# Kernel optimization log

Hardware: AMD Instinct MI355X
Metric: run time of the kernel (lower is better)

## Reference

```python
import math
import jax
import jax.numpy as jnp
from jax import lax
import numpy as np

D_MODEL = 1024
BATCH = 1
SEQ = 16384
DEPTH = 2
DEC_BATCH = 16
DEC_SEQ = 16
PAST_LEN = 4096

CHUNK = 64
D_MIX = 1024
HEAD_DIM = 64
A_HEADS = 8
A_PREV_CHUNKS = 8
REL_CLIP = 128
B_WIDTH = 256
CONV_WIDTH = 3
C_HEADS = 4
C_QK_DIM = 32
C_V_DIM = 64
C_WIDTH = 256
ROPE_DIMS = 8
ROPE_THETA = 500000.0
Q_BLOCK = 128
NORM_EPS = 1e-6
SUBLN_EPS = 1e-5
SPLITS = (512, 512, 512, 512, 256, 256, 256, 256, 256, 256, 256, 256)
D_IN_PROJ = 4096


def rmsnorm(x, g, eps=NORM_EPS):
    xf = x.astype(jnp.float32)
    y = xf * lax.rsqrt(jnp.mean(xf * xf, axis=-1, keepdims=True) + eps)
    return (y * g.astype(jnp.float32)).astype(x.dtype)


def split_projection(h, w_in):
    z = jnp.einsum('bsd,de->bse', h, w_in)
    bounds = np.cumsum(np.array(SPLITS))[:-1].tolist()
    return jnp.split(z, bounds, axis=-1)


def partial_rope(x, pos):
    half = ROPE_DIMS // 2
    inv_freq = ROPE_THETA ** (-jnp.arange(half, dtype=jnp.float32) * (2.0 / ROPE_DIMS))
    ang = pos.astype(jnp.float32)[:, None] * inv_freq[None, :]
    cos = jnp.cos(ang)[:, None, None, :]
    sin = jnp.sin(ang)[:, None, None, :]
    xr = x[..., :ROPE_DIMS].astype(jnp.float32)
    x1, x2 = xr[..., :half], xr[..., half:]
    rot = jnp.concatenate([x1 * cos - x2 * sin, x2 * cos + x1 * sin], axis=-1).astype(x.dtype)
    return jnp.concatenate([rot, x[..., ROPE_DIMS:]], axis=-1)


def rel_bias_lookup(table, dist):
    idx = jnp.clip(dist, -REL_CLIP, REL_CLIP) + REL_CLIP
    return table.astype(jnp.float32)[:, idx]


def band_attention_prompt(q, k, v, rel_bias):
    B, S, H, Dh = q.shape
    nc = S // CHUNK
    band = (A_PREV_CHUNKS + 1) * CHUNK
    pad = ((0, 0), (A_PREV_CHUNKS * CHUNK, 0), (0, 0), (0, 0))
    kp = jnp.pad(k, pad).reshape(B, nc + A_PREV_CHUNKS, CHUNK, H, Dh)
    vp = jnp.pad(v, pad).reshape(B, nc + A_PREV_CHUNKS, CHUNK, H, Dh)
    kb = jnp.concatenate([kp[:, j:j + nc] for j in range(A_PREV_CHUNKS + 1)], axis=2)
    vb = jnp.concatenate([vp[:, j:j + nc] for j in range(A_PREV_CHUNKS + 1)], axis=2)
    qc = q.reshape(B, nc, CHUNK, H, Dh)
    s = jnp.einsum('bcqhd,bckhd->bchqk', qc, kb).astype(jnp.float32) * (Dh ** -0.5)
    r = jnp.arange(band)
    dist = jnp.arange(CHUNK)[:, None] + A_PREV_CHUNKS * CHUNK - r[None, :]
    s = s + rel_bias_lookup(rel_bias, dist)[None, None]
    key_pos = jnp.arange(nc)[:, None] * CHUNK - A_PREV_CHUNKS * CHUNK + r[None, :]
    s = jnp.where((key_pos >= 0)[None, :, None, None, :], s, -jnp.inf)
    p = jax.nn.softmax(s, axis=-1).astype(v.dtype)
    o = jnp.einsum('bchqk,bckhd->bcqhd', p, vb)
    return o.reshape(B, S, H * Dh)


def band_attention_sample(q, k, v, cache_k, cache_v, rel_bias):
    B, T, H, Dh = q.shape
    W = cache_k.shape[1]
    kk = jnp.concatenate([cache_k, k], axis=1)
    vv = jnp.concatenate([cache_v, v], axis=1)
    s = jnp.einsum('bqhd,bkhd->bhqk', q, kk).astype(jnp.float32) * (Dh ** -0.5)
    dist = jnp.arange(T)[:, None] + W - jnp.arange(W + T)[None, :]
    s = s + rel_bias_lookup(rel_bias, dist)[None]
    p = jax.nn.softmax(s, axis=-1).astype(v.dtype)
    o = jnp.einsum('bhqk,bkhd->bqhd', p, vv)
    return o.reshape(B, T, H * Dh)


def causal_conv(up, w, T):
    out = up[:, 0:T] * w[0]
    for j in range(1, CONV_WIDTH):
        out = out + up[:, j:j + T] * w[j]
    return out


def diff_lambda(lq1, lk1, lq2, lk2, lam_init):
    f = lambda a: a.astype(jnp.float32)
    return jnp.exp(jnp.sum(f(lq1) * f(lk1))) - jnp.exp(jnp.sum(f(lq2) * f(lk2))) + lam_init


def diff_combine(s, lam, v):
    p = jax.nn.softmax(s, axis=-1)
    a = p[:, :, 0] - lam * p[:, :, 1]
    return jnp.einsum('bhqk,bkhe->bqhe', a.astype(v.dtype), v)


def diff_attention_prompt(q, k, v, lam):
    B, S, H, _, d = q.shape
    nb = S // Q_BLOCK
    q_blocks = jnp.moveaxis(q.reshape(B, nb, Q_BLOCK, H, 2, d), 1, 0)
    key_chunk = jnp.arange(S) // CHUNK

    def one_block(args):
        qb, bi = args
        q_chunk = (bi * Q_BLOCK + jnp.arange(Q_BLOCK)) // CHUNK
        s = jnp.einsum('bqhmd,bkhmd->bhmqk', qb, k).astype(jnp.float32) * (d ** -0.5)
        s = jnp.where((key_chunk[None, :] <= q_chunk[:, None])[None, None, None], s, -jnp.inf)
        return diff_combine(s, lam, v)

    o = lax.map(one_block, (q_blocks, jnp.arange(nb)))
    return jnp.moveaxis(o, 0, 1).reshape(B, S, H, -1)


def diff_attention_sample(q, k, v, cache_k, cache_v, lam):
    d = q.shape[-1]
    kk = jnp.concatenate([cache_k, k], axis=1)
    vv = jnp.concatenate([cache_v, v], axis=1)
    s = jnp.einsum('bqhmd,bkhmd->bhmqk', q, kk).astype(jnp.float32) * (d ** -0.5)
    return diff_combine(s, lam, vv)


def merge_branches(o_a, a_g, o_b, b_g, o_c, c_g, w_out):
    y = jnp.concatenate([o_a * jax.nn.silu(a_g), o_b * jax.nn.silu(b_g), o_c * jax.nn.silu(c_g)], axis=-1)
    return jnp.einsum('bse,ed->bsd', y, w_out)


def prompt_layer(x, g, w_in, w_out, rel_bias, conv_w, subln_g, lam, lam_init):
    B, S, _ = x.shape
    h = rmsnorm(x, g)
    a_q, a_k, a_v, a_g, b_b, b_c, b_h, b_g, c_q, c_k, c_v, c_g = split_projection(h, w_in)
    k = a_k.reshape(B, S, A_HEADS, HEAD_DIM)
    v = a_v.reshape(B, S, A_HEADS, HEAD_DIM)
    o_a = band_attention_prompt(a_q.reshape(B, S, A_HEADS, HEAD_DIM), k, v, rel_bias)
    keep = min(A_PREV_CHUNKS * CHUNK, S)
    up = jnp.pad(b_c * b_h, ((0, 0), (CONV_WIDTH - 1, 0), (0, 0)))
    o_b = b_b * causal_conv(up, conv_w, S)
    pos = jnp.arange(S)
    cq = partial_rope(c_q.reshape(B, S, C_HEADS, 2, C_QK_DIM), pos)
    ck = partial_rope(c_k.reshape(B, S, C_HEADS, 2, C_QK_DIM), pos)
    cv = c_v.reshape(B, S, C_HEADS, C_V_DIM)
    o = diff_attention_prompt(cq, ck, cv, lam)
    o_c = (rmsnorm(o, subln_g, SUBLN_EPS) * (1.0 - lam_init)).reshape(B, S, C_WIDTH)
    y = x + merge_branches(o_a, a_g, o_b, b_g, o_c, c_g, w_out)
    return y, (k[:, S - keep:], v[:, S - keep:], up[:, -(CONV_WIDTH - 1):], ck, cv)


def sample_layer(x, ca_k, ca_v, c_conv, cc_k, cc_v, g, w_in, w_out, rel_bias, conv_w, subln_g, lam, lam_init):
    B, T, _ = x.shape
    past = cc_k.shape[1]
    h = rmsnorm(x, g)
    a_q, a_k, a_v, a_g, b_b, b_c, b_h, b_g, c_q, c_k, c_v, c_g = split_projection(h, w_in)
    k = a_k.reshape(B, T, A_HEADS, HEAD_DIM)
    v = a_v.reshape(B, T, A_HEADS, HEAD_DIM)
    o_a = band_attention_sample(a_q.reshape(B, T, A_HEADS, HEAD_DIM), k, v, ca_k, ca_v, rel_bias)
    up = jnp.concatenate([c_conv, b_c * b_h], axis=1)
    o_b = b_b * causal_conv(up, conv_w, T)
    pos = past + jnp.arange(T)
    cq = partial_rope(c_q.reshape(B, T, C_HEADS, 2, C_QK_DIM), pos)
    ck = partial_rope(c_k.reshape(B, T, C_HEADS, 2, C_QK_DIM), pos)
    cv = c_v.reshape(B, T, C_HEADS, C_V_DIM)
    o = diff_attention_sample(cq, ck, cv, cc_k, cc_v, lam)
    o_c = (rmsnorm(o, subln_g, SUBLN_EPS) * (1.0 - lam_init)).reshape(B, T, C_WIDTH)
    y = x + merge_branches(o_a, a_g, o_b, b_g, o_c, c_g, w_out)
    return y, (k, v, up[:, -(CONV_WIDTH - 1):], ck, cv)


def setup_inputs(seed: int = 0) -> dict:
    key = jax.random.key(seed)
    ks = jax.random.split(key, 20)
    a_win = min(A_PREV_CHUNKS * CHUNK, PAST_LEN)

    def nrm(k, shape, scale=1.0):
        return scale * jax.random.normal(k, shape, dtype=jnp.float32)

    return {
        'x_prompt': nrm(ks[0], (BATCH, SEQ, D_MODEL)),
        'x_sample': nrm(ks[1], (DEC_BATCH, DEC_SEQ, D_MODEL)),
        'cache_a_k': nrm(ks[2], (DEPTH, DEC_BATCH, a_win, A_HEADS, HEAD_DIM)),
        'cache_a_v': nrm(ks[3], (DEPTH, DEC_BATCH, a_win, A_HEADS, HEAD_DIM)),
        'state_conv': nrm(ks[4], (DEPTH, DEC_BATCH, CONV_WIDTH - 1, B_WIDTH)),
        'cache_c_k': nrm(ks[5], (DEPTH, DEC_BATCH, PAST_LEN, C_HEADS, 2, C_QK_DIM)),
        'cache_c_v': nrm(ks[6], (DEPTH, DEC_BATCH, PAST_LEN, C_HEADS, C_V_DIM)),
        'norm_g': 1.0 + nrm(ks[7], (DEPTH, D_MODEL), 0.05),
        'w_in': nrm(ks[8], (DEPTH, D_MODEL, D_IN_PROJ), D_MODEL ** -0.5),
        'w_out': nrm(ks[9], (DEPTH, D_MIX, D_MODEL), D_MIX ** -0.5),
        'rel_bias': nrm(ks[10], (DEPTH, A_HEADS, 2 * REL_CLIP + 1), 0.2),
        'conv_w': nrm(ks[11], (DEPTH, CONV_WIDTH, B_WIDTH), CONV_WIDTH ** -0.5),
        'lam_q1': nrm(ks[12], (DEPTH, C_QK_DIM), 0.1),
        'lam_k1': nrm(ks[13], (DEPTH, C_QK_DIM), 0.1),
        'lam_q2': nrm(ks[14], (DEPTH, C_QK_DIM), 0.1),
        'lam_k2': nrm(ks[15], (DEPTH, C_QK_DIM), 0.1),
        'subln_g': 1.0 + nrm(ks[16], (DEPTH, C_V_DIM), 0.05),
        'final_g': 1.0 + nrm(ks[17], (D_MODEL,), 0.05),
    }


def reference(x_prompt, x_sample, cache_a_k, cache_a_v, state_conv, cache_c_k, cache_c_v,
              norm_g, w_in, w_out, rel_bias, conv_w, lam_q1, lam_k1, lam_q2, lam_k2, subln_g, final_g):
    xp, xs = x_prompt, x_sample
    p_ak, p_av, p_conv, p_ck, p_cv = [], [], [], [], []
    s_ak, s_av, s_conv, s_ck, s_cv = [], [], [], [], []
    for l in range(DEPTH):
        lam_init = 0.8 - 0.6 * math.exp(-0.3 * l)
        lam = diff_lambda(lam_q1[l], lam_k1[l], lam_q2[l], lam_k2[l], lam_init)
        xp, (ak, av, cs, ck, cv) = prompt_layer(xp, norm_g[l], w_in[l], w_out[l], rel_bias[l],
                                                conv_w[l], subln_g[l], lam, lam_init)
        p_ak.append(ak); p_av.append(av); p_conv.append(cs); p_ck.append(ck); p_cv.append(cv)
        xs, (ak, av, cs, ck, cv) = sample_layer(xs, cache_a_k[l], cache_a_v[l], state_conv[l],
                                                cache_c_k[l], cache_c_v[l], norm_g[l], w_in[l], w_out[l],
                                                rel_bias[l], conv_w[l], subln_g[l], lam, lam_init)
        s_ak.append(ak); s_av.append(av); s_conv.append(cs); s_ck.append(ck); s_cv.append(cv)
    y_prompt = rmsnorm(xp, final_g)
    y_sample = rmsnorm(xs, final_g)
    return (y_prompt, y_sample,
            jnp.stack(p_ak), jnp.stack(p_av), jnp.stack(p_conv), jnp.stack(p_ck), jnp.stack(p_cv),
            jnp.stack(s_ak), jnp.stack(s_av), jnp.stack(s_conv), jnp.stack(s_ck), jnp.stack(s_cv))
```

## Files before the change

### kernel.hip

```cpp
#include <hip/hip_runtime.h>
#include <hip/hip_cooperative_groups.h>
#include <cstdio>
#include <cstdint>
namespace cg = cooperative_groups;
namespace pg8 {
#define PG8_LAS __attribute__((address_space(3)))
typedef unsigned short bf16_t;
typedef short bf16x8 __attribute__((ext_vector_type(8)));
typedef float f32x4 __attribute__((ext_vector_type(4)));
typedef unsigned u32x4 __attribute__((ext_vector_type(4)));
constexpr int BM = 256, BK = 64, HALF = 128, HTB = HALF * BK * 2  , STAGE_BYTES = 8 * HTB, NXCD = 8, WGM = 8;

__host__ __device__ __forceinline__ int lds_byte(int r, int c) { const int st = (r >> 4) * 2 + (c >> 5), rr = r & 15, cc = c & 31, ob = rr * 64 + cc * 2; return st * 1024 + (ob ^ (((ob >> 9) & 1) << 5)); }
__host__ __device__ __forceinline__ void stage_rc(int b, int& R, int& C) { const int st = b / 1024, sb = b % 1024, swz = sb ^ (((sb >> 9) & 1) << 5); R = (st >> 1) * 16 + swz / 64; C = (st & 1) * 32 + (swz % 64) / 2; }
__host__ __device__ __forceinline__ int perm32(int rho) { const int n = rho >> 4, i = rho & 15; return 8 * (i >> 2) + 4 * n + (i & 3); }

struct Unit { int pm, pn; };
struct Gemm { const bf16_t* A; const bf16_t* Bt; int M, N, K; };

struct StaticOrder {
    int nM, nN, nwg, G, c;
    __host__ __device__ void init(int M, int N, int G_, int c_) { nM = M / BM; nN = N / BM; nwg = nM * nN; G = G_; c = c_; }
    __host__ __device__ bool next(int i, Unit& u) const {
        const long L = (long)i * G + c; if (L >= nwg) return false;
// ... 307 lines not shown
#pragma unroll
    for (int mp = 0; mp < (WIDE ? 0 : NMAP); ++mp) { int qrow = qoff0 + r32; if (qrow >= d.nq) qrow = d.nq - 1;
      const bf16_t* qp = d.q + (size_t)qrow * ZLD;
#pragma unroll
      for (int st = 0; st < NSTEP; ++st) qf[mp][st] = *(const bf16x8*)(qp + KC(mp) + st * 16 + hi * 8); }
    f32x16 O[NMAP][2]; float mref[NMAP], lsum[NMAP];
#pragma unroll
    for (int mp = 0; mp < NMAP; ++mp) { mref[mp] = 0.f; lsum[mp] = 0.f;
#pragma unroll
        for (int db = 0; db < 2; ++db)
#pragma unroll
            for (int i = 0; i < 16; ++i) O[mp][db][i] = 0.f; }
    const int lrow = tid >> 3, lch = tid & 7;
    const int kwoff = lrow * KPITCH + lch * 16, vwoff = (lch >> 2) * 4096 + lrow * 64 + (lch & 3) * 16;
    const int kroff = r32 * KPITCH + hi * 16;
    const int vroff = (4 * hi + ((lane & 15) >> 2)) * 64 + ((lane >> 4) & 1) * 32 + (lane & 3) * 8;
    u32x4 stK[2], stV[2];
    const int nit = (d.nt + 1) >> 1; bool started = false;
#define AT_ISSUE(IT) do { if (!WIDE) _Pragma("unroll") for (int i_ = 0; i_ < 2; ++i_) { const int t_ = 2 * (IT) + i_; if (t_ < d.nt && t_ >= d.ntc) { int r_ = lrow; if (t_ == d.nt - 1 && r_ >= d.lastv) r_ = d.lastv - 1; \
        const size_t off_ = ((size_t)(t_ - d.ntc) * 64 + r_) * ZLD + lch * 8; stK[i_] = *(const u32x4*)(d.kz + off_); stV[i_] = *(const u32x4*)(d.vz + off_); } } } while (0)
#define AT_WRITE(IT, BUF) do { _Pragma("unroll") for (int i_ = 0; i_ < 2; ++i_) { const int t_ = 2 * (IT) + i_; if (t_ < d.nt) { u32x4 kk_, vv_; if (WIDE) { const size_t off_ = ((size_t)t_ * 64 + lrow) * ZLD + lch * 8; kk_ = *(const u32x4*)(d.kz + off_); vv_ = *(const u32x4*)(d.vz + off_); } else if (t_ >= d.ntc) { kk_ = stK[i_]; vv_ = stV[i_]; } else { \
        const size_t off_ = ((size_t)t_ * 64 + lrow) * d.cp + lch * 8; const f32x4 a_ = *(const f32x4*)(d.kc + off_), b_ = *(const f32x4*)(d.kc + off_ + 4), c_ = *(const f32x4*)(d.vc + off_), e_ = *(const f32x4*)(d.vc + off_ + 4); \
        kk_ = (u32x4){cvtpk(a_[0], a_[1]), cvtpk(a_[2], a_[3]), cvtpk(b_[0], b_[1]), cvtpk(b_[2], b_[3])}; vv_ = (u32x4){cvtpk(c_[0], c_[1]), cvtpk(c_[2], c_[3]), cvtpk(e_[0], e_[1]), cvtpk(e_[2], e_[3])}; } \
        *(LAS u32x4*)((BUF) + i_ * TILE_BYTES + kwoff) = kk_; *(LAS u32x4*)((BUF) + i_ * TILE_BYTES + KT_BYTES + vwoff) = vv_; } } } while (0)
    unsigned pf_dummy = 0;
    const int pf_tile = tid >> 8, pf_v = (tid >> 7) & 1, pf_row = (tid >> 1) & 63, pf_line = tid & 1;
#define AT_TOUCH(IT) do { const int t_ = 2 * (IT) + pf_tile; if (t_ < d.ntc) { const float* p_ = (pf_v ? d.vc : d.kc) + ((size_t)t_ * 64 + pf_row) * d.cp + pf_line * 32; \
        asm volatile("global_load_dword %0, %1, off" : "=v"(pf_dummy) : "v"(p_) : "memory"); } } while (0)
    if (d.ntc > 0) { AT_TOUCH(1); AT_TOUCH(2); }
    AT_ISSUE(0);
    if (BIAS) { ((LAS float*)(lds + TAB_OFF))[tid] = tabv0 * LOG2E; if (tid + 512 < TAB_N) ((LAS float*)(lds + TAB_OFF))[tid + 512] = tabv1 * LOG2E; }
    for (int it = 0; it < nit; ++it) {
        const ldsp buf = lds + (it & 1) * BUF_BYTES;
        AT_WRITE(it, buf);
        __builtin_amdgcn_s_waitcnt(0); asm volatile("" : "+v"(pf_dummy));
        __syncthreads();
#pragma nounroll
        for (int sub = 0; sub < NSUB; ++sub) {
        const int t = 2 * it + (WIDE ? sub : ks);
        const bool vis = (t >= tlo && t <= thi);
        const ldsp Kt = buf + (WIDE ? sub : ks) * TILE_BYTES, Vt = Kt + KT_BYTES;
        bf16x8 kf0[2 * NSTEP];
        if (vis) {
#pragma unroll
            for (int st = 0; st < (WIDE ? 2 : NSTEP); ++st) { kf0[2 * st] = *(const LAS bf16x8*)(Kt + kroff + (st * 16) * 2); kf0[2 * st + 1] = *(const LAS bf16x8*)(Kt + kroff + 32 * KPITCH + (st * 16) * 2); }
        }
        __builtin_amdgcn_sched_barrier(0);
        if (sub == 0 && it + 1 < nit) AT_ISSUE(it + 1);
        if (sub == 0 && d.ntc > 0) AT_TOUCH(it + 3);
        __builtin_amdgcn_sched_barrier(0);
        if (vis) {
            const int valid = (t == d.nt - 1) ? d.lastv : 64;
            f32x16 S0[NMAP], S1[NMAP];
#define AT_BIAS(MP) do { const int qb_ = d.qpos0 + qoff0 + (WIDE ? 32 * (MP) : 0), kp0_ = d.kpos0 + 64 * t; \
                if (qb_ - (kp0_ + 63) >= 128) { const float c_ = tab[TAB_DDMAX - 128]; _Pragma("unroll") for (int i = 0; i < 16; ++i) { S0[MP][i] += c_; S1[MP][i] += c_; } } \
                else { int j0_ = TAB_DDMAX - (qb_ + r32 - kp0_ - 4 * hi); asm volatile("" : "+v"(j0_)); const LAS float* tb_ = tab + j0_; \
                    _Pragma("unroll") for (int i = 0; i < 16; ++i) { S0[MP][i] += tb_[(i & 3) + 8 * (i >> 2)]; S1[MP][i] += tb_[(i & 3) + 8 * (i >> 2) + 32]; } } } while (0)
#define AT_QK(MP) do { f32x16 negm_; _Pragma("unroll") for (int i = 0; i < 16; ++i) negm_[i] = -mref[MP]; \
                _Pragma("unroll") for (int st = 0; st < NSTEP; ++st) { \
                    const bf16x8 a0_ = *(const LAS bf16x8*)(Kt + kroff + (KC(MP) + st * 16) * 2); \
                    const bf16x8 a1_ = *(const LAS bf16x8*)(Kt + kroff + 32 * KPITCH + (KC(MP) + st * 16) * 2); \
                    if (st == 0) { S0[MP] = MFMA32(a0_, QFRAG(MP, st), negm_); S1[MP] = MFMA32(a1_, QFRAG(MP, st), negm_); } \
                    else { S0[MP] = MFMA32(a0_, QFRAG(MP, st), S0[MP]); S1[MP] = MFMA32(a1_, QFRAG(MP, st), S1[MP]); } } \
                if (BIAS) AT_BIAS(MP); \
                if (0) { const int qpos = d.qpos0 + 32 * qg + r32, kp0 = d.kpos0 + 64 * t; \
                    if (d.qpos0 + 32 * qg - (kp0 + 63) >= 128) { const float c = tab[256]; _Pragma("unroll") for (int i = 0; i < 16; ++i) { S0[MP][i] += c; S1[MP][i] += c; } } \
                    else { _Pragma("unroll") for (int i = 0; i < 16; ++i) { int dd = qpos - (kp0 + crow(i, hi)); int d0 = min(max(dd, -128), 128), d1 = min(max(dd - 32, -128), 128); S0[MP][i] += tab[d0 + 128]; S1[MP][i] += tab[d1 + 128]; } } } \
                if (valid < 64) { _Pragma("unroll") for (int i = 0; i < 16; ++i) { const int k = crow(i, hi); if (k >= valid) S0[MP][i] = NEG_BIG; if (k + 32 >= valid) S1[MP][i] = NEG_BIG; } } } while (0)
#define AT_SLOW(MP) do { asm volatile("s_nop 15\n\ts_nop 7" : "+v"(S0[MP]), "+v"(S1[MP])); \
                float ra_ = max3f(S0[MP][0], S0[MP][1], S1[MP][0]), rb_ = max3f(S0[MP][2], S0[MP][3], S1[MP][1]); ra_ = max3f(ra_, S1[MP][2], S1[MP][3]); \
                _Pragma("unroll") for (int i = 4; i < 16; i += 4) { ra_ = max3f(ra_, S0[MP][i], S0[MP][i + 1]); rb_ = max3f(rb_, S0[MP][i + 2], S0[MP][i + 3]); ra_ = max3f(ra_, S1[MP][i], S1[MP][i + 1]); rb_ = max3f(rb_, S1[MP][i + 2], S1[MP][i + 3]); } \
                const float rm_ = xhalf_max(max2f(ra_, rb_)); \
                const float dl_ = started ? fmaxf(rm_, 0.f) : rm_, al_ = started ? __builtin_amdgcn_exp2f(-dl_) : 1.f; \
                mref[MP] += dl_; lsum[MP] *= al_; \
                _Pragma("unroll") for (int i = 0; i < 16; ++i) { S0[MP][i] -= dl_; S1[MP][i] -= dl_; } \
                _Pragma("unroll") for (int db = 0; db < 2; ++db) _Pragma("unroll") for (int i = 0; i < 16; ++i) O[MP][db][i] *= al_; } while (0)
#define AT_EXPSUM(MP) do { sa = 0.f; sb = 0.f; \
                _Pragma("unroll") for (int i = 0; i < 16; ++i) { S0[MP][i] = __builtin_amdgcn_exp2f(S0[MP][i]); S1[MP][i] = __builtin_amdgcn_exp2f(S1[MP][i]); } \
                _Pragma("unroll") for (int i = 0; i < 16; i += 8) { sa = sum8_s(sa, S0[MP][i], S0[MP][i + 1], S0[MP][i + 2], S0[MP][i + 3], S0[MP][i + 4], S0[MP][i + 5], S0[MP][i + 6], S0[MP][i + 7]); \
                    sb = sum8_s(sb, S1[MP][i], S1[MP][i + 1], S1[MP][i + 2], S1[MP][i + 3], S1[MP][i + 4], S1[MP][i + 5], S1[MP][i + 6], S1[MP][i + 7]); } } while (0)
#define AT_CVT(MP) do { _Pragma("unroll") for (int s_ = 0; s_ < 2; ++s_) { \
                u32x4 w0_ = {cvtpk(S0[MP][8 * s_], S0[MP][8 * s_ + 1]), cvtpk(S0[MP][8 * s_ + 2], S0[MP][8 * s_ + 3]), cvtpk(S0[MP][8 * s_ + 4], S0[MP][8 * s_ + 5]), cvtpk(S0[MP][8 * s_ + 6], S0[MP][8 * s_ + 7])}; \
                u32x4 w1_ = {cvtpk(S1[MP][8 * s_], S1[MP][8 * s_ + 1]), cvtpk(S1[MP][8 * s_ + 2], S1[MP][8 * s_ + 3]), cvtpk(S1[MP][8 * s_ + 4], S1[MP][8 * s_ + 5]), cvtpk(S1[MP][8 * s_ + 6], S1[MP][8 * s_ + 7])}; \
                Pf[s_] = __builtin_bit_cast(bf16x8, w0_); Pf[2 + s_] = __builtin_bit_cast(bf16x8, w1_); } } while (0)
#define AT_VF(J) ({ const s16x4 lo_ = vfr[2 * (J)], hh_ = vfr[2 * (J) + 1]; (bf16x8){lo_[0], lo_[1], lo_[2], lo_[3], hh_[0], hh_[1], hh_[2], hh_[3]}; })
#define AT_VLOAD() do { _Pragma("unroll") for (int j_ = 0; j_ < 8; ++j_) { vfr[2 * j_] = vtr(Vt + vroff + (j_ & 1) * 4096 + (j_ >> 1) * 1024); vfr[2 * j_ + 1] = vtr(Vt + vroff + (j_ & 1) * 4096 + (j_ >> 1) * 1024 + 512); } } while (0)
#define SBAR() __builtin_amdgcn_sched_barrier(0)
            float sa, sb; bf16x8 Pf[4]; s16x4 vfr[16];
            { f32x16 negm_;
#pragma unroll
              for (int i = 0; i < 16; ++i) negm_[i] = -mref[0];
#pragma unroll
              for (int st = 0; st < NSTEP; ++st) {
                  const bf16x8 q_ = QFRAG(0, st);
                  const bf16x8 ka_ = (WIDE && st >= 2) ? *(const LAS bf16x8*)(Kt + kroff + (st * 16) * 2) : kf0[2 * st], kb_ = (WIDE && st >= 2) ? *(const LAS bf16x8*)(Kt + kroff + 32 * KPITCH + (st * 16) * 2) : kf0[2 * st + 1];
                  if (st == 0) { S0[0] = MFMA32(ka_, q_, negm_); S1[0] = MFMA32(kb_, q_, negm_); }
                  else { S0[0] = MFMA32(ka_, q_, S0[0]); S1[0] = MFMA32(kb_, q_, S1[0]); } }
              if (BIAS) AT_BIAS(0);
              if (0) { const int qpos = d.qpos0 + 32 * qg + r32, kp0 = d.kpos0 + 64 * t;
                  if (d.qpos0 + 32 * qg - (kp0 + 63) >= 128) { const float c = tab[256];
#pragma unroll
                      for (int i = 0; i < 16; ++i) { S0[0][i] += c; S1[0][i] += c; } }
                  else {
#pragma unroll
                      for (int i = 0; i < 16; ++i) { int dd = qpos - (kp0 + crow(i, hi)); int d0 = min(max(dd, -128), 128), d1 = min(max(dd - 32, -128), 128); S0[0][i] += tab[d0 + 128]; S1[0][i] += tab[d1 + 128]; } } }
              if (valid < 64) {
#pragma unroll
                  for (int i = 0; i < 16; ++i) { const int k = crow(i, hi); if (k >= valid) S0[0][i] = NEG_BIG; if (k + 32 >= valid) S1[0][i] = NEG_BIG; } } }
            if (!started) AT_SLOW(0);
            if (NMAP == 2) {
                constexpr int M1 = NMAP - 1;
                bf16x8 kf1[4]; f32x16 negm1; bf16x8 wka = kf1[0], wkb = kf1[0];
                bf16x8 wq = wka;
                if (WIDE) { wka = *(const LAS bf16x8*)(Kt + kroff); wkb = *(const LAS bf16x8*)(Kt + kroff + 32 * KPITCH); wq = QFRAG(M1, 0); }
                if (!WIDE) {
#pragma unroll
                for (int st = 0; st < 2; ++st) { kf1[2 * st] = *(const LAS bf16x8*)(Kt + kroff + (32 + st * 16) * 2); kf1[2 * st + 1] = *(const LAS bf16x8*)(Kt + kroff + 32 * KPITCH + (32 + st * 16) * 2); } }
#pragma unroll
                for (int i = 0; i < 16; ++i) negm1[i] = -mref[M1];
                sa = 0.f; sb = 0.f;
                SBAR();
#pragma unroll
                for (int g = 0; g < 4; ++g) {
                    if (WIDE) {
                        bf16x8 na_ = wka, nb_ = wkb;
                        if (g < 3) { na_ = *(const LAS bf16x8*)(Kt + kroff + ((g + 1) * 16) * 2); nb_ = *(const LAS bf16x8*)(Kt + kroff + 32 * KPITCH + ((g + 1) * 16) * 2); }
                        bf16x8 nq_ = wq;
                        if (g < 3) nq_ = QFRAG(M1, (g + 1) % NSTEP);
                        if (g == 0) { S0[M1] = MFMA32(wka, wq, negm1); S1[M1] = MFMA32(wkb, wq, negm1); }
                        else { S0[M1] = MFMA32(wka, wq, S0[M1]); S1[M1] = MFMA32(wkb, wq, S1[M1]); }
                        wka = na_; wkb = nb_; wq = nq_;
                    } else {
                    if (g == 0) S0[M1] = MFMA32(kf1[0], qf[M1][0], negm1); else if (g == 1) S1[M1] = MFMA32(kf1[1], qf[M1][0], negm1);
                    else if (g == 2) S0[M1] = MFMA32(kf1[2], qf[M1][1], S0[M1]); else S1[M1] = MFMA32(kf1[3], qf[M1][1], S1[M1]); }
                    SBAR();
#pragma unroll
                    for (int i = 4 * g; i < 4 * g + 4; ++i) { S0[0][i] = __builtin_amdgcn_exp2f(S0[0][i]); S1[0][i] = __builtin_amdgcn_exp2f(S1[0][i]); }
                    if (g & 1) sb = sum8_s(sb, S0[0][4 * g], S0[0][4 * g + 1], S0[0][4 * g + 2], S0[0][4 * g + 3], S1[0][4 * g], S1[0][4 * g + 1], S1[0][4 * g + 2], S1[0][4 * g + 3]);
                    else sa = sum8_s(sa, S0[0][4 * g], S0[0][4 * g + 1], S0[0][4 * g + 2], S0[0][4 * g + 3], S1[0][4 * g], S1[0][4 * g + 1], S1[0][4 * g + 2], S1[0][4 * g + 3]);
                    SBAR();
                }
                if (WIDE) AT_BIAS(M1);
                if (valid < 64) {
#pragma unroll
                    for (int i = 0; i < 16; ++i) { const int k = crow(i, hi); if (k >= valid) S0[M1][i] = NEG_BIG; if (k + 32 >= valid) S1[M1][i] = NEG_BIG; } }
            } else AT_EXPSUM(0);
            if (started && __any(!(sa + sb <= REDO_LIMIT))) { AT_QK(0); AT_SLOW(0); AT_EXPSUM(0); }
            lsum[0] += sa + sb;
            AT_VLOAD();
            AT_CVT(0);
            if (NMAP == 2) {
                constexpr int M1 = NMAP - 1;
                if (!started) AT_SLOW(M1);
                sa = 0.f; sb = 0.f;
                SBAR();
#pragma unroll
                for (int j = 0; j < 8; ++j) {
                    O[0][j & 1] = MFMA32(AT_VF(j), Pf[j >> 1], O[0][j & 1]);
                    SBAR();
                    S0[M1][2 * j] = __builtin_amdgcn_exp2f(S0[M1][2 * j]); S0[M1][2 * j + 1] = __builtin_amdgcn_exp2f(S0[M1][2 * j + 1]);
                    S1[M1][2 * j] = __builtin_amdgcn_exp2f(S1[M1][2 * j]); S1[M1][2 * j + 1] = __builtin_amdgcn_exp2f(S1[M1][2 * j + 1]);
                    if (j & 1) sb = sum4_s(sb, S0[M1][2 * j], S0[M1][2 * j + 1], S1[M1][2 * j], S1[M1][2 * j + 1]); else sa = sum4_s(sa, S0[M1][2 * j], S0[M1][2 * j + 1], S1[M1][2 * j], S1[M1][2 * j + 1]);
                    SBAR();
                }
                if (started && __any(!(sa + sb <= REDO_LIMIT))) { AT_QK(M1); AT_SLOW(M1); AT_EXPSUM(M1); }
                lsum[M1] += sa + sb;
#pragma unroll
                for (int k = 0; k < 4; ++k) {
                    const f32x16& sx = (k < 2) ? S0[M1] : S1[M1]; const int b = 8 * (k & 1);
                    const u32x4 w_ = {cvtpk(sx[b], sx[b + 1]), cvtpk(sx[b + 2], sx[b + 3]), cvtpk(sx[b + 4], sx[b + 5]), cvtpk(sx[b + 6], sx[b + 7])};
                    Pf[k] = __builtin_bit_cast(bf16x8, w_);
                    SBAR();
                    O[M1][0] = MFMA32(AT_VF(2 * k), Pf[k], O[M1][0]); O[M1][1] = MFMA32(AT_VF(2 * k + 1), Pf[k], O[M1][1]);
                    SBAR();
                }
            } else {
#pragma unroll
                for (int j = 0; j < 8; ++j) O[0][j & 1] = MFMA32(AT_VF(j), Pf[j >> 1], O[0][j & 1]);
            }
#undef AT_SLOW
#undef AT_EXPSUM
#undef AT_CVT
#undef AT_VF
#undef AT_VLOAD
#undef SBAR
#undef AT_BIAS
            started = true;
#undef AT_QK
        }
        }
    }
#undef AT_ISSUE
#undef AT_TOUCH
#undef AT_WRITE
    __syncthreads();
    if (!started) {
#pragma unroll
        for (int mp = 0; mp < NMAP; ++mp) mref[mp] = NEG_BIG;
    }
    u32x2 gpre[8];
    if (MODE == 1 && ks == 0 && qg < d.nqg) { const int row_ = min(32 * qg + r32, d.nq - 1);
#pragma unroll
        for (int j = 0; j < 8; ++j) gpre[j] = *(const u32x2*)(d.gate + (size_t)row_ * ZLD + 32 * (j >> 2) + 8 * (j & 3) + 4 * hi); }
    const ldsp cw = lds + COMB_OFF + qg * COMB_WAVE;
    if (!WIDE && ks == 1 && qg < d.nqg) {
#pragma unroll
        for (int mp = 0; mp < NMAP; ++mp) {
#pragma unroll
            for (int db = 0; db < 2; ++db)
#pragma unroll
                for (int i = 0; i < 16; ++i) *(LAS float*)(cw + ((mp * 2 + db) * 16 + i) * 256 + lane * 4) = O[mp][db][i];
            *(LAS float*)(cw + 16384 + (mp * 2) * 256 + lane * 4) = mref[mp]; *(LAS float*)(cw + 16384 + (mp * 2 + 1) * 256 + lane * 4) = lsum[mp];
        }
    }
    __syncthreads();
    if (WIDE) {
#pragma unroll
        for (int mp = 0; mp < NMAP; ++mp) {
            const float fin = 1.0f / xhalf_sum(lsum[mp]); const int row = qoff0 + 32 * mp + r32;
#pragma unroll
            for (int db = 0; db < 2; ++db)
#pragma unroll
                for (int g4 = 0; g4 < 4; ++g4) {
                    const int d0 = 32 * db + 8 * g4 + 4 * hi;
                    const u32x2 gw = *(const u32x2*)(d.gate + (size_t)row * ZLD + d0);
                    const float y0 = O[mp][db][4 * g4] * fin * bf_lo(gw.x), y1 = O[mp][db][4 * g4 + 1] * fin * bf_hi(gw.x), y2 = O[mp][db][4 * g4 + 2] * fin * bf_lo(gw.y), y3 = O[mp][db][4 * g4 + 3] * fin * bf_hi(gw.y);
                    *(u32x2*)(d.y + (size_t)row * 1024 + d0) = (u32x2){cvtpk(y0, y1), cvtpk(y2, y3)};
                }
        }
    } else
    if (ks == 0 && qg < d.nqg) {
        float linv[NMAP];
#pragma unroll
        for (int mp = 0; mp < NMAP; ++mp) {
            const float mb = *(const LAS float*)(cw + 16384 + (mp * 2) * 256 + lane * 4), lb = *(const LAS float*)(cw + 16384 + (mp * 2 + 1) * 256 + lane * 4);
            const float mt = fmaxf(mref[mp], mb), aa = __builtin_amdgcn_exp2f(mref[mp] - mt), ab = __builtin_amdgcn_exp2f(mb - mt);
            const float l = xhalf_sum(lsum[mp] * aa + lb * ab);
            linv[mp] = 1.0f / l;
#pragma unroll
            for (int db = 0; db < 2; ++db)
#pragma unroll
                for (int i = 0; i < 16; ++i) O[mp][db][i] = O[mp][db][i] * aa + *(const LAS float*)(cw + ((mp * 2 + db) * 16 + i) * 256 + lane * 4) * ab;
        }
        float fin = 1.f;
        if (MODE == 0) {
            const float i1 = linv[0], i2 = lam * linv[NMAP - 1]; float ss = 0.f;
#pragma unroll
            for (int db = 0; db < 2; ++db)
#pragma unroll
                for (int i = 0; i < 16; ++i) { const float o = O[0][db][i] * i1 - O[NMAP - 1][db][i] * i2; O[0][db][i] = o; ss += o * o; }
            ss = xhalf_sum(ss);
            int sel_ = lsel; asm volatile("" : "+s"(sel_));
            fin = __builtin_amdgcn_rsqf(ss * (1.0f / 64.0f) + 1e-5f) * ((sel_ == 0) ? 0.8f : 0.6444909324090307f);
        } else fin = linv[0];
        const int row = 32 * qg + r32;
        if (row < d.nq) {
#pragma unroll
            for (int db = 0; db < 2; ++db)
#pragma unroll
                for (int g4 = 0; g4 < 4; ++g4) {
                    const int d0 = 32 * db + 8 * g4 + 4 * hi;
                    const u32x2 gw = (MODE == 1) ? gpre[db * 4 + g4] : *(const u32x2*)(d.gate + (size_t)row * ZLD + d0);
                    f32x4 sg = {1.f, 1.f, 1.f, 1.f}; if (MODE == 0) sg = *(const f32x4*)(subg + d0);
                    const float y0 = O[0][db][4 * g4] * fin * sg[0] * bf_lo(gw.x), y1 = O[0][db][4 * g4 + 1] * fin * sg[1] * bf_hi(gw.x);
                    const float y2 = O[0][db][4 * g4 + 2] * fin * sg[2] * bf_lo(gw.y), y3 = O[0][db][4 * g4 + 3] * fin * sg[3] * bf_hi(gw.y);
                    *(u32x2*)(d.y + (size_t)row * 1024 + d0) = (u32x2){cvtpk(y0, y1), cvtpk(y2, y3)};
                }
        }
    }
}
#undef KC
#undef QFRAG
using namespace pg8;
#ifndef P1_ALIGN
#define P1_ALIGN true
#endif
constexpr size_t WS_CTL = WSO_CTL, CTL_BYTES = 1u << 20, WS_SSQ0 = WSO_SSQ0, WS_ROPE = WSO_ROPE, WS_WIN = WSO_WIN, WS_WOUT = WSO_WOUT, WS_XB = WSO_XB, WS_YMIX = WSO_YMIX, WS_X1 = WSO_X1, WS_Z = WSO_Z, WS_END = WSO_END;
static_assert((size_t)MROWS * 1024 * 2 <= 36u * (1u << 20) && (size_t)MROWS * 1024 * 4 <= 68u * (1u << 20) && (size_t)MROWS * 4096 * 2 <= 132u * (1u << 20), "ws map");
constexpr int CTL_Q0 = 0, CTL_SI = 64, CTL_SM = 128, CTL_SSQ1 = 16384, CTL_SSQ2 = 16384 + 32768;
static_assert((CTL_SSQ2 + MROWS) * 4 <= (int)CTL_BYTES, "ctl");
constexpr size_t O_Y = OO_Y, O_CONVP = OO_CONVP, O_CONVS = OO_CONVS, O_END = OO_END;
struct Args { const float* in[18]; float* out; unsigned char* ws; };

__device__ __forceinline__ float wave_sum(float v) {
#pragma unroll
    for (int o = 1; o < 64; o <<= 1) v += __shfl_xor(v, o);
    return v;
}
__device__ __forceinline__ unsigned f2bf(float f) { unsigned u = __builtin_bit_cast(unsigned, f); return (u + 0x7fffu + ((u >> 16) & 1u)) >> 16; }
__device__ __forceinline__ unsigned pk2(float lo, float hi) { return f2bf(lo) | (f2bf(hi) << 16); }
__device__ __forceinline__ void p0_transpose_item(const float* W, const float* g, int K, int N, bf16_t* WT, LAS float* scr, int item, int lane) {
    const int nblk = N / 32, kb = item / nblk, nb = item % nblk, k0 = 64 * kb, n0 = 32 * nb;
#pragma unroll 8
    for (int i = 0; i < 32; ++i) { const int kk = 2 * i + (lane >> 5); const float gs = g ? g[k0 + kk] : 1.f; scr[kk * 33 + (lane & 31)] = W[(size_t)(k0 + kk) * N + n0 + (lane & 31)] * gs; }
    asm volatile("s_waitcnt lgkmcnt(0)" ::: "memory");
    const int c = lane & 7;
#pragma unroll
    for (int j = 0; j < 4; ++j) { const int n = (lane >> 3) + 8 * j; const LAS float* s = scr + (8 * c) * 33 + n;
        u32x4 o; o.x = pk2(s[0 * 33], s[1 * 33]); o.y = pk2(s[2 * 33], s[3 * 33]); o.z = pk2(s[4 * 33], s[5 * 33]); o.w = pk2(s[6 * 33], s[7 * 33]);
        *(u32x4*)(WT + (size_t)(n0 + n) * K + k0 + 8 * c) = o; }
    asm volatile("s_waitcnt lgkmcnt(0)" ::: "memory");
}

__global__ void __launch_bounds__(512) fwd_megakernel(Args args) {
    extern __shared__ __attribute__((aligned(16))) unsigned char lds_raw[];
    cg::grid_group grid = cg::this_grid();
    const ldsp lds = (ldsp)lds_raw;
    const int tid = threadIdx.x, lane = tid & 63, wave = __builtin_amdgcn_readfirstlane(tid >> 6);
    const int G = gridDim.x, bx = blockIdx.x;
    unsigned char* ws = args.ws; float* out = args.out;
    unsigned* ctl = (unsigned*)(ws + WS_CTL);
    float* SSQ0 = (float*)(ws + WS_SSQ0); float* SSQ1 = (float*)ctl + CTL_SSQ1; float* SSQ2 = (float*)ctl + CTL_SSQ2;
    float* ROPE = (float*)(ws + WS_ROPE);
    bf16_t* WIN = (bf16_t*)(ws + WS_WIN); bf16_t* WOUT = (bf16_t*)(ws + WS_WOUT);
    bf16_t* XB = (bf16_t*)(ws + WS_XB); bf16_t* YMIX = (bf16_t*)(ws + WS_YMIX); float* X1 = (float*)(ws + WS_X1); bf16_t* Z = (bf16_t*)(ws + WS_Z);
    const float* x_p = args.in[0]; const float* x_s = args.in[1];

    {
        LAS float* scr = (LAS float*)(lds + wave * 16384);
        const int gw = bx * 8 + wave, NGW = G * 8;
        constexpr int I_IN = (1024 / 64) * (4096 / 32), I_OUT = (1024 / 64) * (1024 / 32), NITEMS = 2 * I_IN + 2 * I_OUT;
        for (int it = gw; it < NITEMS; it += NGW) {
            int r = it;
            if (r < 2 * I_IN) { const int l = r / I_IN; r -= l * I_IN; p0_transpose_item(args.in[8] + (size_t)l * 1024 * 4096, args.in[7] + l * 1024, 1024, 4096, WIN + (size_t)l * 4096 * 1024, scr, r, lane); }
            else { r -= 2 * I_IN; const int l = r / I_OUT; r -= l * I_OUT; p0_transpose_item(args.in[9] + (size_t)l * 1024 * 1024, nullptr, 1024, 1024, WOUT + (size_t)l * 1024 * 1024, scr, r, lane); }
        }
        for (int m = gw; m < MROWS; m += NGW) {
            const float* xr = (m < NPROMPT) ? x_p + (size_t)m * 1024 : x_s + (size_t)(m - NPROMPT) * 1024;
            f32x4 v[4]; float s = 0.f;
#pragma unroll
            for (int j = 0; j < 4; ++j) { v[j] = *((const f32x4*)xr + lane + 64 * j); s += (v[j][0] * v[j][0] + v[j][1] * v[j][1]) + (v[j][2] * v[j][2] + v[j][3] * v[j][3]); }
            s = wave_sum(s);
            if (lane == 0) SSQ0[m] = s;
#pragma unroll
            for (int j = 0; j < 4; ++j) *((u32x2*)(XB + (size_t)m * 1024) + lane + 64 * j) = (u32x2){cvtpk(v[j][0], v[j][1]), cvtpk(v[j][2], v[j][3])};
        }
        for (int e = bx * 512 + tid; e < MROWS * 4; e += G * 512) {
            const int row = e >> 2, i = e & 3; const int pos = (row < NPROMPT) ? row : 4096 + ((row - NPROMPT) & 15);
            const float invf = (i == 0) ? 1.0f : (i == 1 ? 0.037606030930863934f : (i == 2 ? 0.0014142135623730950f : 5.318295896944988e-05f));
            const float ang = (float)pos * invf;
            const double rev = (double)ang * 0.15915494309189535; const float fr = (float)(rev - __builtin_rint(rev));
            ROPE[(size_t)row * 8 + i] = __builtin_amdgcn_cosf(fr); ROPE[(size_t)row * 8 + 4 + i] = __builtin_amdgcn_sinf(fr);
        }
    }
    grid.sync();

    for (int l = 0; l < 2; ++l) {
        {
            pg8::Gemm g{XB, WIN + (size_t)l * 4096 * 1024, NPROMPT, 4096, 1024}; pg8::StaticOrder S; S.init(NPROMPT, 4096, G, bx);
            pg8::EpiIn E{ws, out, l};

#ifndef NO_GEMM1
            pg8::gemm_phase<pg8::EpiIn, pg8::StaticOrder, P1_ALIGN, true>(lds, g, S, E);
#ifdef PROBE_P1X
            if (l == 0) { grid.sync(); pg8::gemm_phase<pg8::EpiIn, pg8::StaticOrder, true, true>(lds, g, S, E); }
#endif
#endif

        }
        grid.sync();
        {
            const float lam_init = (l == 0) ? 0.2f : 0.35550906759096927f;
            float d1 = 0.f, d2 = 0.f;
            for (int i = 0; i < 32; ++i) { d1 += args.in[12][l * 32 + i] * args.in[13][l * 32 + i]; d2 += args.in[14][l * 32 + i] * args.in[15][l * 32 + i]; }
            const float lam = __int_as_float(__builtin_amdgcn_readfirstlane(__float_as_int(__expf(d1) - __expf(d2) + lam_init))), dummy_oml_ = 0.f; const int oml = l;
            const float* subg = args.in[16] + l * 64;
            volatile LAS int* misc = (volatile LAS int*)(lds + MISC_OFF);
            constexpr int N_SI = 16, N_PC = 512, N_SC = 64, N_PA = 1024, N_SA = 128, N_CV = 130, N_SO = 4, N_TOT = N_SI + N_PC + N_SC + N_PA + N_SA + N_CV + N_SO;
            constexpr unsigned N_SMIX = N_SC + N_SA + 2;
#ifndef PROBE_P2X
#define PROBE_P2X 1
#endif
            for (int rep = 0; rep < ((l == 0) ? PROBE_P2X : 1); ++rep) {
            if (rep > 0) grid.sync();
            for (;;) {
                __syncthreads();
                if (tid == 0) misc[0] = (int)atomicAdd(ctl + CTL_Q0 + l + 2 * rep, 1u);
                __syncthreads();
                int ui = misc[0]; ui = __builtin_amdgcn_readfirstlane(ui);
                if (ui >= N_TOT) break;
                AU d; d.tabsrc = nullptr; d.kc = nullptr; d.vc = nullptr; d.cp = 0; d.ntc = 0; d.lastv = 64; d.nqg = 4; d.tlo1 = 0; d.thi1 = -1; d.qpos0 = 0; d.kpos0 = 0;
                int kind;
                int idx = ui;
                if (idx < 16) kind = 5; else if (idx < 256) { kind = 0; idx -= 16; } else if (idx < 320) { kind = 1; idx -= 256; } else if (idx < 448) { kind = 3; idx -= 320; } else if (idx < 450) { kind = 4; idx = 128 + (idx - 448); }
                else if (idx < 454) { kind = 6; idx -= 450; } else if (idx < 726) { kind = 0; idx = 240 + (idx - 454); } else if (idx < 1750) { kind = 2; idx -= 726; } else { kind = 4; idx -= 1750; }
#ifdef PROBE_ONLY_KIND
                if (rep > 0 && kind != PROBE_ONLY_KIND) continue;
#endif
                if (rep > 0 && kind >= 5) continue;
                const bool smp_unit = (kind == 1 || kind == 3 || (kind == 4 && idx >= 128));
                if (smp_unit || kind == 6) {
                    if (tid == 0) {
                        unsigned* cnt = ctl + (kind == 6 ? CTL_SM : CTL_SI) + l; const unsigned want = (kind == 6) ? N_SMIX : (unsigned)N_SI;
                        while (__hip_atomic_load(cnt, __ATOMIC_RELAXED, __HIP_MEMORY_SCOPE_AGENT) < want) __builtin_amdgcn_s_sleep(8);
                        __builtin_amdgcn_fence(__ATOMIC_ACQUIRE, "agent");
                        asm volatile("s_waitcnt vmcnt(0)" ::: "memory");
                    }
                    __syncthreads();
                }
                if (kind >= 5) {
                    if (kind == 5) { pg8::Gemm g{XB, WIN + (size_t)l * 4096 * 1024, MROWS, 4096, 1024}; pg8::OneUnit S{64, idx}; pg8::EpiIn E{ws, out, l};
                        pg8::gemm_phase<pg8::EpiIn, pg8::OneUnit, false, true>(lds, g, S, E); }
                    else { pg8::Gemm g{YMIX, WOUT + (size_t)l * 1024 * 1024, MROWS, 1024, 1024}; pg8::OneUnit S{64, idx}; pg8::EpiOut E{ws, x_p, x_s, l, args.in[17], out};
                        pg8::gemm_phase<pg8::EpiOut, pg8::OneUnit, false, true>(lds, g, S, E); }
                }
                else if (kind == 0) {
                    const int u = 127 - (idx >> 2), h = idx & 3; const size_t r0 = (size_t)128 * u;
                    d.q = Z + r0 * ZLD + 3072 + 64 * h; d.nq = 128; d.nt = 2 * u + 2; d.kz = Z + 3328 + 64 * h; d.vz = Z + 3584 + 64 * h;
                    d.tlo0 = 0; d.thi0 = d.nt - 2; d.tlo1 = 0; d.thi1 = d.nt - 1; d.gate = Z + r0 * ZLD + 3840 + 64 * h; d.y = YMIX + r0 * 1024 + 768 + 64 * h;

#ifndef NO_ATTN0
                    attn_unit<0>(d, lds, lam, oml, subg);
#endif

                } else if (kind == 1) {
                    const int b = idx >> 2, h = idx & 3; const size_t r0 = (size_t)NPROMPT + 16 * b;
                    d.q = Z + r0 * ZLD + 3072 + 64 * h; d.nq = 16; d.nt = 65; d.ntc = 64; d.cp = 256;
                    d.kc = args.in[5] + ((size_t)(l * 16 + b) * 4096) * 256 + 64 * h; d.vc = args.in[6] + ((size_t)(l * 16 + b) * 4096) * 256 + 64 * h;
                    d.kz = Z + r0 * ZLD + 3328 + 64 * h; d.vz = Z + r0 * ZLD + 3584 + 64 * h; d.lastv = 16; d.nqg = 1; d.tlo0 = 0; d.thi0 = 64;
                    d.gate = Z + r0 * ZLD + 3840 + 64 * h; d.y = YMIX + r0 * 1024 + 768 + 64 * h;

#ifndef NO_ATTN0
                    attn_unit<0>(d, lds, lam, oml, subg);
#endif

                } else if (kind == 2 || kind == 3) {
                    int h;
                    if (kind == 2) {
                        h = idx & 7; const int cp = idx >> 3, c0 = max(0, 2 * cp - 8); const size_t r0 = (size_t)128 * cp;
                        d.q = Z + r0 * ZLD + 64 * h; d.nq = 128; d.nt = 2 * cp + 2 - c0; d.kz = Z + (size_t)64 * c0 * ZLD + 512 + 64 * h; d.vz = Z + (size_t)64 * c0 * ZLD + 1024 + 64 * h;
                        d.tlo0 = 0; d.thi0 = 2 * cp - c0; d.tlo1 = max(0, 2 * cp + 1 - 8) - c0; d.thi1 = 2 * cp + 1 - c0; d.qpos0 = 128 * cp; d.kpos0 = 64 * c0;
                        d.gate = Z + r0 * ZLD + 1536 + 64 * h; d.y = YMIX + r0 * 1024 + 64 * h;
                    } else {
                        h = idx & 7; const int b = idx >> 3; const size_t r0 = (size_t)NPROMPT + 16 * b;
                        d.q = Z + r0 * ZLD + 64 * h; d.nq = 16; d.nt = 9; d.ntc = 8; d.cp = 512;
                        d.kc = args.in[2] + ((size_t)(l * 16 + b) * 512) * 512 + 64 * h; d.vc = args.in[3] + ((size_t)(l * 16 + b) * 512) * 512 + 64 * h;
                        d.kz = Z + r0 * ZLD + 512 + 64 * h; d.vz = Z + r0 * ZLD + 1024 + 64 * h; d.lastv = 16; d.nqg = 1; d.tlo0 = 0; d.thi0 = 8; d.qpos0 = 512; d.kpos0 = 0;
                        d.gate = Z + r0 * ZLD + 1536 + 64 * h; d.y = YMIX + r0 * 1024 + 64 * h;
                    }
                    d.tabsrc = args.in[10] + (size_t)(l * 8 + h) * 257;

#ifndef NO_ATTN1
                    attn_unit<1>(d, lds, 0.f, 0, nullptr);
#endif

                } else {
                    int tq_ = threadIdx.x; asm volatile("" : "+v"(tq_));
                    const int c8 = (tq_ & 31) * 8, rr = tq_ >> 5;
                    const float* cw = args.in[11] + (size_t)l * 3 * 256 + c8;
                    float w0[8], w1[8], w2[8];
#pragma unroll
                    for (int j = 0; j < 8; ++j) { w0[j] = cw[j]; w1[j] = cw[256 + j]; w2[j] = cw[512 + j]; }
                    for (int g = 0; g < 8; ++g) {
                        const int row = 128 * idx + 16 * g + rr; const bool smp = row >= NPROMPT; const int t = smp ? ((row - NPROMPT) & 15) : row, b = (row - NPROMPT) >> 4;
                        const bf16_t* zr = Z + (size_t)row * ZLD;
                        float u0[8], u1[8], u2[8];
                        { const u32x4 c = *(const u32x4*)(zr + 2304 + c8), hh = *(const u32x4*)(zr + 2560 + c8);
#pragma unroll
                          for (int j = 0; j < 4; ++j) { u0[2 * j] = bf_lo(c[j]) * bf_lo(hh[j]); u0[2 * j + 1] = bf_hi(c[j]) * bf_hi(hh[j]); } }
                        if (t >= 1) { const u32x4 c = *(const u32x4*)(zr - ZLD + 2304 + c8), hh = *(const u32x4*)(zr - ZLD + 2560 + c8);
#pragma unroll
                          for (int j = 0; j < 4; ++j) { u1[2 * j] = bf_lo(c[j]) * bf_lo(hh[j]); u1[2 * j + 1] = bf_hi(c[j]) * bf_hi(hh[j]); } }
                        else if (smp) { const float* sp = args.in[4] + ((size_t)(l * 16 + b) * 2 + 1) * 256 + c8;
#pragma unroll
                          for (int j = 0; j < 8; ++j) u1[j] = sp[j]; }
                        else {
#pragma unroll
                          for (int j = 0; j < 8; ++j) u1[j] = 0.f; }
                        if (t >= 2) { const u32x4 c = *(const u32x4*)(zr - 2 * ZLD + 2304 + c8), hh = *(const u32x4*)(zr - 2 * ZLD + 2560 + c8);
#pragma unroll
                          for (int j = 0; j < 4; ++j) { u2[2 * j] = bf_lo(c[j]) * bf_lo(hh[j]); u2[2 * j + 1] = bf_hi(c[j]) * bf_hi(hh[j]); } }
                        else if (smp) { const float* sp = args.in[4] + ((size_t)(l * 16 + b) * 2 + t) * 256 + c8;
#pragma unroll
                          for (int j = 0; j < 8; ++j) u2[j] = sp[j]; }
                        else {
#pragma unroll
                          for (int j = 0; j < 8; ++j) u2[j] = 0.f; }
                        const u32x4 bb = *(const u32x4*)(zr + 2048 + c8), bg = *(const u32x4*)(zr + 2816 + c8);
                        float y[8];
#pragma unroll
                        for (int j = 0; j < 4; ++j) {
                            y[2 * j] = bf_lo(bb[j]) * (u2[2 * j] * w0[2 * j] + u1[2 * j] * w1[2 * j] + u0[2 * j] * w2[2 * j]) * bf_lo(bg[j]);
                            y[2 * j + 1] = bf_hi(bb[j]) * (u2[2 * j + 1] * w0[2 * j + 1] + u1[2 * j + 1] * w1[2 * j + 1] + u0[2 * j + 1] * w2[2 * j + 1]) * bf_hi(bg[j]); }
                        *(u32x4*)(YMIX + (size_t)row * 1024 + 512 + c8) = (u32x4){cvtpk(y[0], y[1]), cvtpk(y[2], y[3]), cvtpk(y[4], y[5]), cvtpk(y[6], y[7])};
                        float* so = nullptr;
                        if (!smp && row >= NPROMPT - 2) so = out + O_CONVP + (size_t)l * 512 + (size_t)(row - (NPROMPT - 2)) * 256 + c8;
                        if (smp && t >= 14) so = out + O_CONVS + (size_t)l * 8192 + (size_t)b * 512 + (size_t)(t - 14) * 256 + c8;
                        if (so) { *(f32x4*)so = (f32x4){u0[0], u0[1], u0[2], u0[3]}; *(f32x4*)(so + 4) = (f32x4){u0[4], u0[5], u0[6], u0[7]}; }
                    }
                }
                if (smp_unit || kind == 5) {
                    asm volatile("s_waitcnt vmcnt(0)" ::: "memory");
                    __syncthreads();
                    if (tid == 0) { __builtin_amdgcn_fence(__ATOMIC_RELEASE, "agent"); asm volatile("s_waitcnt vmcnt(0)" ::: "memory");
                        __hip_atomic_fetch_add(ctl + (kind == 5 ? CTL_SI : CTL_SM) + l, 1u, __ATOMIC_RELAXED, __HIP_MEMORY_SCOPE_AGENT); }
                }
            }
            }
        }
        grid.sync();
        {
            pg8::Gemm g{YMIX, WOUT + (size_t)l * 1024 * 1024, NPROMPT, 1024, 1024}; pg8::StaticOrder S; S.init(NPROMPT, 1024, G, bx);
            pg8::EpiOut E{ws, x_p, x_s, l, args.in[17], out};

#ifndef NO_GEMM2
            pg8::gemm_phase<pg8::EpiOut, pg8::StaticOrder, true, true>(lds, g, S, E);
#endif

            if (l == 1 && wave == 0 && bx < MROWS - NPROMPT) {
                int ln_ = threadIdx.x; asm volatile("" : "+v"(ln_)); ln_ &= 63;
                const int lane = ln_;
                const int m = NPROMPT + bx; const float rs = __builtin_amdgcn_rsqf(SSQ2[m] * (1.0f / 1024.0f) + 1e-6f);
#pragma unroll
                for (int j = 0; j < 4; ++j) { const f32x4 v = *((const f32x4*)(X1 + (size_t)m * 1024) + lane + 64 * j); *((f32x4*)(out + O_Y + (size_t)m * 1024) + lane + 64 * j) = v * rs * *((const f32x4*)args.in[17] + lane + 64 * j); }
            }
        }
        if (l == 0) grid.sync();
    }
}

extern "C" void kernel_launch(void* const* d_in, const int* in_sizes, int n_in, void* d_out, int out_size, void* d_ws, size_t ws_size, hipStream_t stream) {
    static int grid_blocks = 0;
    if (!grid_blocks) {
        if (n_in != 18 || (size_t)out_size != O_END || ws_size < WS_END) { fprintf(stderr, "kernel_launch: unexpected shapes n_in %d out %d ws %zu\n", n_in, out_size, ws_size); grid_blocks = -1; return; }
        int dev = 0, cus = 0, per_cu = 0;
        hipGetDevice(&dev); hipDeviceGetAttribute(&cus, hipDeviceAttributeMultiprocessorCount, dev);
        hipFuncSetAttribute((const void*)fwd_megakernel, hipFuncAttributeMaxDynamicSharedMemorySize, LDS_BYTES);
        hipOccupancyMaxActiveBlocksPerMultiprocessor(&per_cu, (const void*)fwd_megakernel, 512, LDS_BYTES);
        if (per_cu < 1) { fprintf(stderr, "kernel_launch: occupancy query says %d blocks per CU\n", per_cu); per_cu = 1; }
        if (per_cu > 1) per_cu = 1;
        grid_blocks = cus * per_cu;
    }
    if (grid_blocks < 0) return;
    hipMemsetAsync((char*)d_ws + WS_CTL, 0, CTL_BYTES, stream);
    Args a{};
    for (int i = 0; i < 18; ++i) a.in[i] = (const float*)d_in[i];
    a.out = (float*)d_out; a.ws = (unsigned char*)d_ws;
    void* kargs[] = {&a};
    hipError_t e = hipLaunchCooperativeKernel((const void*)fwd_megakernel, dim3(grid_blocks), dim3(512), kargs, LDS_BYTES, stream);
    if (e != hipSuccess) fprintf(stderr, "cooperative launch failed: %s (grid %d)\n", hipGetErrorString(e), grid_blocks);
}
```

Before: 1.405 ms.

## Replace in-loop grid syncs with hierarchical per-XCD atomic barrier

Adds a two-level barrier: blocks first arrive on a per-XCD counter, then one leader per XCD arrives on a top-level counter, and waiters spin on per-XCD generation words. The five grid.sync calls inside the layer loop are replaced with this barrier. The goal is to cut the cost of cooperative-groups grid sync by keeping most spinning traffic local to an XCD. In exchange it brings custom memory-ordering and fence logic, a spin timeout escape hatch that could break correctness, and a one-time setup pass that counts blocks per XCD.

```diff
diff --git a/kernel.hip b/kernel.hip
--- a/kernel.hip
+++ b/kernel.hip
@@ -633,6 +633,77 @@
     asm volatile("s_waitcnt lgkmcnt(0)" ::: "memory");
 }
 
+#define XB_TMO      128
+#define XB_XCNT(j)  (256  + 64 * (j))
+#define XB_XSUB(j)  (1280 + 64 * (j))
+#define XB_XGEN(j)  (2304 + 64 * (j))
+#define XB_TOP      3328
+#define XB_TOPGEN   3392
+#define XCD_BAR_WORDS 3456
+#define XB_SPIN_CAP (1u << 18)
+
+__device__ __forceinline__ unsigned xb_ld(unsigned* p)              { return __hip_atomic_load(p, __ATOMIC_RELAXED, __HIP_MEMORY_SCOPE_AGENT); }
+__device__ __forceinline__ unsigned xb_add(unsigned* p, unsigned v) { return __hip_atomic_fetch_add(p, v, __ATOMIC_RELAXED, __HIP_MEMORY_SCOPE_AGENT); }
+__device__ __forceinline__ unsigned xb_xcc_id() { return (unsigned)__builtin_amdgcn_s_getreg((3 << 11) | 20) & 0xFu; }
+#define XB_SPIN(cond, bar) do { unsigned _sp = 0; while (cond) { __builtin_amdgcn_s_sleep(1); \
+    if ((++_sp & 255u) == 0u) { if (xb_ld(&(bar)[XB_TMO])) break; if (_sp > XB_SPIN_CAP) { atomicAdd(&(bar)[XB_TMO], 1u); break; } } } } while (0)
+
+struct XcdBarrier {
+    unsigned* bar; unsigned x;
+    volatile LAS unsigned* st;
+};
+
+__device__ __forceinline__ XcdBarrier xcd_barrier_post(unsigned* bar, volatile LAS unsigned* st) {
+    XcdBarrier b; b.bar = bar; b.x = xb_xcc_id(); b.st = st;
+    if (threadIdx.x == 0) (void)xb_add(&bar[XB_XCNT(b.x)], 1u);
+    return b;
+}
+__device__ __forceinline__ void xcd_barrier_complete(unsigned* bar, unsigned x, unsigned& nloc, unsigned& nx) {
+    const unsigned G = gridDim.x * gridDim.y * gridDim.z;
+    unsigned sum, cnt, mine, sp = 0u;
+    for (;;) {
+        sum = 0u; cnt = 0u; mine = 0u;
+#pragma unroll
+        for (unsigned j = 0; j < 16; ++j) { const unsigned c = xb_ld(&bar[XB_XCNT(j)]); sum += c; cnt += (c > 0u) ? 1u : 0u; mine = (j == x) ? c : mine; }
+        if (sum == G) break;
+        __builtin_amdgcn_s_sleep(1);
+        if ((++sp & 255u) == 0u) { if (xb_ld(&bar[XB_TMO])) break; if (sp > XB_SPIN_CAP) { atomicAdd(&bar[XB_TMO], 1u); break; } }
+    }
+    nloc = mine > 0u ? mine : 1u; nx = cnt > 0u ? cnt : 1u;
+}
+
+__device__ __forceinline__ void xcd_barrier(const XcdBarrier& b) {
+    asm volatile("s_waitcnt vmcnt(0)" ::: "memory");
+    __syncthreads();
+    if (threadIdx.x == 0) {
+        unsigned* bar = b.bar;
+        __builtin_amdgcn_s_waitcnt(0);
+        unsigned nloc = b.st[0], nx = b.st[1];
+        if (nloc == 0u) { xcd_barrier_complete(bar, b.x, nloc, nx); b.st[0] = nloc; b.st[1] = nx; }
+        const unsigned old = xb_add(&bar[XB_XSUB(b.x)], 1u);
+        const unsigned gen = old / nloc;
+        if (old + 1u == (gen + 1u) * nloc) {
+            __builtin_amdgcn_fence(__ATOMIC_RELEASE, "agent");
+            asm volatile("s_waitcnt vmcnt(0)" ::: "memory");
+            const unsigned og = xb_add(&bar[XB_TOP], 1u);
+            const unsigned tg = og / nx;
+            if (og + 1u == (tg + 1u) * nx) xb_add(&bar[XB_TOPGEN], 1u);
+            else XB_SPIN(xb_ld(&bar[XB_TOPGEN]) == tg, bar);
+            __builtin_amdgcn_fence(__ATOMIC_ACQUIRE, "agent");
+            xb_add(&bar[XB_XGEN(b.x)], 1u);
+            asm volatile("s_waitcnt vmcnt(0)" ::: "memory");
+        } else {
+            XB_SPIN(xb_ld(&bar[XB_XGEN(b.x)]) == gen, bar);
+            __builtin_amdgcn_fence(__ATOMIC_ACQUIRE, "agent");
+            asm volatile("s_waitcnt vmcnt(0)" ::: "memory");
+        }
+    }
+    __syncthreads();
+}
+
+constexpr int CTL_XBAR = 8192;
+static_assert(CTL_XBAR + XCD_BAR_WORDS <= CTL_SSQ1, "ctl map");
+
 __global__ void __launch_bounds__(512) fwd_megakernel(Args args) {
     extern __shared__ __attribute__((aligned(16))) unsigned char lds_raw[];
     cg::grid_group grid = cg::this_grid();
@@ -646,6 +717,10 @@
     bf16_t* WIN = (bf16_t*)(ws + WS_WIN); bf16_t* WOUT = (bf16_t*)(ws + WS_WOUT);
     bf16_t* XB = (bf16_t*)(ws + WS_XB); bf16_t* YMIX = (bf16_t*)(ws + WS_YMIX); float* X1 = (float*)(ws + WS_X1); bf16_t* Z = (bf16_t*)(ws + WS_Z);
     const float* x_p = args.in[0]; const float* x_s = args.in[1];
+    volatile LAS unsigned* xb_st = (volatile LAS unsigned*)(lds + MISC_OFF + 16);
+    if (tid < 2) xb_st[tid] = 0u;
+    __syncthreads();
+    const XcdBarrier xbar = xcd_barrier_post(ctl + CTL_XBAR, xb_st);
 
     {
         LAS float* scr = (LAS float*)(lds + wave * 16384);
@@ -675,6 +750,9 @@
         }
     }
     grid.sync();
+#ifdef PROBE_SYNCX
+    for (int i_ = 0; i_ < PROBE_SYNCX; ++i_) grid.sync();
+#endif
 
     for (int l = 0; l < 2; ++l) {
         {
@@ -689,7 +767,7 @@
 #endif
 
         }
-        grid.sync();
+        xcd_barrier(xbar);
         {
             const float lam_init = (l == 0) ? 0.2f : 0.35550906759096927f;
             float d1 = 0.f, d2 = 0.f;
@@ -829,7 +907,7 @@
             }
             }
         }
-        grid.sync();
+        xcd_barrier(xbar);
         {
             pg8::Gemm g{YMIX, WOUT + (size_t)l * 1024 * 1024, NPROMPT, 1024, 1024}; pg8::StaticOrder S; S.init(NPROMPT, 1024, G, bx);
             pg8::EpiOut E{ws, x_p, x_s, l, args.in[17], out};
@@ -846,7 +924,7 @@
                 for (int j = 0; j < 4; ++j) { const f32x4 v = *((const f32x4*)(X1 + (size_t)m * 1024) + lane + 64 * j); *((f32x4*)(out + O_Y + (size_t)m * 1024) + lane + 64 * j) = v * rs * *((const f32x4*)args.in[17] + lane + 64 * j); }
             }
         }
-        if (l == 0) grid.sync();
+        if (l == 0) xcd_barrier(xbar);
     }
 }
 
```

New measurement: 1.274 ms. 9.4% less time.
